# Kernel optimization log

Hardware: AMD Instinct MI355X
Metric: run time of the kernel (lower is better)

Reference implementation:

```python
"""One hybrid decoder layer with three parallel causal token-mixer branches.

The branches are a short gated convolution, forgetting attention and memory
cross-attention. They are merged by per-channel sigmoid gates and followed by
a squared-ReLU MLP.

Inputs:
  x   (BATCH, SEQ, D_MODEL)          residual stream
  mem (BATCH, MEM_TOKENS, D_MODEL)   fixed memory tokens
  plus the learned parameters built in setup_inputs().
Output: (BATCH, SEQ, D_MODEL)
"""
import math
import jax, jax.numpy as jnp
from jax import lax

D_MODEL = 2048
BATCH = 2
SEQ = 4096
DEPTH = 1

EPS = 1e-6
BLOCK_Q = 128
CONV_WIDTH = D_MODEL // 2
CONV_TAPS = 3
FOX_HEAD_DIM = 128
FOX_HEADS = (D_MODEL // 2) // FOX_HEAD_DIM
FOX_WIDTH = FOX_HEADS * FOX_HEAD_DIM
MEM_TOKENS = 256
MEM_HEADS = 4
MEM_HEAD_DIM = (D_MODEL // 2) // MEM_HEADS
MEM_WIDTH = MEM_HEADS * MEM_HEAD_DIM
N_BRANCHES = 3
D_FF = 4 * D_MODEL
IN_COLS = 3 * CONV_WIDTH + 3 * FOX_WIDTH + FOX_HEADS + MEM_WIDTH + N_BRANCHES * D_MODEL


def _rms(x, g):
    xf = x.astype(jnp.float32)
    y = xf * lax.rsqrt(jnp.mean(xf * xf, axis=-1, keepdims=True) + EPS)
    return (y * g.astype(jnp.float32)).astype(x.dtype)


def _causal_dwconv(u, w):
    s = u.shape[1]
    up = jnp.pad(u, ((0, 0), (CONV_TAPS - 1, 0), (0, 0)))
    y = w[0] * up[:, 0:s]
    for i in range(1, CONV_TAPS):
        y = y + w[i] * up[:, i:i + s]
    return y


def _forgetting_attention(q, k, v, log_f):
    b, s, h, d = q.shape
    nb = s // BLOCK_Q
    c = jnp.cumsum(log_f, axis=1).transpose(0, 2, 1)
    qh = q.transpose(0, 2, 1, 3)
    kh = k.transpose(0, 2, 1, 3)
    vh = v.transpose(0, 2, 1, 3)
    q_blocks = qh.reshape(b, h, nb, BLOCK_Q, d).transpose(2, 0, 1, 3, 4)
    c_blocks = c.reshape(b, h, nb, BLOCK_Q).transpose(2, 0, 1, 3)
    pos_blocks = jnp.arange(s).reshape(nb, BLOCK_Q)
    kpos = jnp.arange(s)
    scale = 1.0 / math.sqrt(d)

    def one_block(args):
        qb, cb, pb = args
        logits = jnp.einsum('bhqd,bhkd->bhqk', qb, kh,
                            preferred_element_type=jnp.float32) * scale
        logits = logits + (cb[..., None] - c[:, :, None, :])
        logits = jnp.where(pb[:, None] >= kpos[None, :], logits, -jnp.inf)
        p = jax.nn.softmax(logits, axis=-1)
        return jnp.einsum('bhqk,bhkd->bhqd', p.astype(vh.dtype), vh)

    out = lax.map(one_block, (q_blocks, c_blocks, pos_blocks))
    return out.transpose(1, 0, 3, 2, 4).reshape(b, s, h * d)


def _memory_attention(qm, mem, mem_norm_g, w_mem_kv, mem_q_g, mem_k_g):
    b, s, _, _ = qm.shape
    m = mem.shape[1]
    kv = _rms(mem, mem_norm_g) @ w_mem_kv
    km = kv[..., :MEM_WIDTH].reshape(b, m, MEM_HEADS, MEM_HEAD_DIM)
    vm = kv[..., MEM_WIDTH:].reshape(b, m, MEM_HEADS, MEM_HEAD_DIM)
    qm = _rms(qm, mem_q_g)
    km = _rms(km, mem_k_g)
    logits = jnp.einsum('bshd,bmhd->bhsm', qm, km,
                        preferred_element_type=jnp.float32) / math.sqrt(MEM_HEAD_DIM)
    p = jax.nn.softmax(logits, axis=-1)
    out = jnp.einsum('bhsm,bmhd->bshd', p.astype(vm.dtype), vm)
    return out.reshape(b, s, MEM_WIDTH)


def setup_inputs(seed: int = 0) -> dict:
    key = jax.random.key(seed)
    ks = jax.random.split(key, 20)
    f32 = jnp.float32

    def nrm(k, shape, fan_in):
        return jax.random.normal(k, shape, f32) * (fan_in ** -0.5)

    def gain(k, n):
        return 1.0 + 0.02 * jax.random.normal(k, (n,), f32)

    return {
        "x": jax.random.normal(ks[0], (BATCH, SEQ, D_MODEL), f32),
        "mem": jax.random.normal(ks[1], (BATCH, MEM_TOKENS, D_MODEL), f32),
        "norm1_g": gain(ks[2], D_MODEL),
        "w_in": nrm(ks[3], (D_MODEL, IN_COLS), D_MODEL),
        "b_f": jax.random.uniform(ks[4], (FOX_HEADS,), f32, minval=1.0, maxval=4.0),
        "conv_w": nrm(ks[5], (CONV_TAPS, CONV_WIDTH), CONV_TAPS),
        "fox_q_g": gain(ks[6], FOX_HEAD_DIM),
        "fox_k_g": gain(ks[7], FOX_HEAD_DIM),
        "mem_norm_g": gain(ks[8], D_MODEL),
        "w_mem_kv": nrm(ks[9], (D_MODEL, 2 * MEM_WIDTH), D_MODEL),
        "mem_q_g": gain(ks[10], MEM_HEAD_DIM),
        "mem_k_g": gain(ks[11], MEM_HEAD_DIM),
        "w_conv_out": nrm(ks[12], (CONV_WIDTH, D_MODEL), CONV_WIDTH),
        "w_fox_out": nrm(ks[13], (FOX_WIDTH, D_MODEL), FOX_WIDTH),
        "w_mem_out": nrm(ks[14], (MEM_WIDTH, D_MODEL), MEM_WIDTH),
        "w_out": nrm(ks[15], (D_MODEL, D_MODEL), D_MODEL),
        "norm2_g": gain(ks[16], D_MODEL),
        "w_up": nrm(ks[17], (D_MODEL, D_FF), D_MODEL),
        "w_down": nrm(ks[18], (D_FF, D_MODEL), D_FF),
    }


def reference(x, mem, norm1_g, w_in, b_f, conv_w, fox_q_g, fox_k_g, mem_norm_g,
              w_mem_kv, mem_q_g, mem_k_g, w_conv_out, w_fox_out, w_mem_out,
              w_out, norm2_g, w_up, w_down):
    b, s, _ = x.shape
    for _layer in range(DEPTH):
        h = _rms(x, norm1_g)
        proj = h @ w_in
        o = 0
        conv_bg = proj[..., o:o + CONV_WIDTH]; o += CONV_WIDTH
        conv_cg = proj[..., o:o + CONV_WIDTH]; o += CONV_WIDTH
        conv_v = proj[..., o:o + CONV_WIDTH]; o += CONV_WIDTH
        fq = proj[..., o:o + FOX_WIDTH]; o += FOX_WIDTH
        fk = proj[..., o:o + FOX_WIDTH]; o += FOX_WIDTH
        fv = proj[..., o:o + FOX_WIDTH]; o += FOX_WIDTH
        f_logit = proj[..., o:o + FOX_HEADS]; o += FOX_HEADS
        mq = proj[..., o:o + MEM_WIDTH]; o += MEM_WIDTH
        gate_logit = proj[..., o:o + N_BRANCHES * D_MODEL]

        y_conv = conv_bg * _causal_dwconv(conv_cg * conv_v, conv_w)
        o_conv = y_conv @ w_conv_out

        fq = _rms(fq.reshape(b, s, FOX_HEADS, FOX_HEAD_DIM), fox_q_g)
        fk = _rms(fk.reshape(b, s, FOX_HEADS, FOX_HEAD_DIM), fox_k_g)
        fv = fv.reshape(b, s, FOX_HEADS, FOX_HEAD_DIM)
        log_f = jax.nn.log_sigmoid(f_logit.astype(jnp.float32) + b_f.astype(jnp.float32))
        o_fox = _forgetting_attention(fq, fk, fv, log_f) @ w_fox_out

        mq = mq.reshape(b, s, MEM_HEADS, MEM_HEAD_DIM)
        o_mem = _memory_attention(mq, mem, mem_norm_g, w_mem_kv, mem_q_g, mem_k_g) @ w_mem_out

        g = jax.nn.sigmoid(gate_logit).reshape(b, s, N_BRANCHES, D_MODEL)
        merged = g[:, :, 0] * o_conv + g[:, :, 1] * o_fox + g[:, :, 2] * o_mem
        x = x + merged @ w_out

        h2 = _rms(x, norm2_g)
        x = x + jnp.square(jax.nn.relu(h2 @ w_up)) @ w_down
    return x
```

## Files before the change

### kernel.hip

```cpp
#include <hip/hip_runtime.h>
#include <hip/hip_bf16.h>
#include <cstdio>
#include <cstdint>

typedef unsigned short bf16_t;
typedef short bf16x8 __attribute__((ext_vector_type(8)));
typedef float f32x4 __attribute__((ext_vector_type(4)));
typedef float f32x16 __attribute__((ext_vector_type(16)));
typedef unsigned u32x4 __attribute__((ext_vector_type(4)));
typedef unsigned u32x2 __attribute__((ext_vector_type(2)));

constexpr int BATCH = 2, SEQ = 4096, DM = 2048, M = BATCH * SEQ;
constexpr int CW = 1024, FH = 8, FD = 128, MT = 256, MH = 4, MD = 256, DFF = 8192;
constexpr int IN_COLS = 13320, OC_FL = 6144;
constexpr int NPACK = 13312;
constexpr int PJ = 7168;
constexpr int PC_BG = 0, PC_CG = 1024, PC_V = 2048, PC_FQ = 3072, PC_FK = 4096, PC_FV = 5120, PC_MQ = 6144;
constexpr int NG = 6144;
constexpr float EPS = 1e-6f;
constexpr float LOG2E = 1.4426950408889634f;
constexpr float C2F = 0.08838834764831845f * LOG2E;
constexpr float C2M = 0.0625f * LOG2E;

constexpr size_t MiB = 1u << 20;
constexpr size_t WS_CTL = 0;
constexpr size_t WS_WIN = 1 * MiB;
constexpr size_t WS_WC = 61 * MiB;
constexpr size_t WS_WOUT = 73 * MiB;
constexpr size_t WS_WUP = 81 * MiB;
constexpr size_t WS_WDN = 113 * MiB;
constexpr size_t WS_HB = 145 * MiB;
constexpr size_t WS_PROJ = 179 * MiB;
constexpr size_t WS_GATES = 291 * MiB;
constexpr size_t WS_KV = 387 * MiB;
constexpr size_t WS_VMT = 389 * MiB;
constexpr size_t WS_PM = 390 * MiB;
constexpr size_t WS_LF = 406 * MiB;
constexpr size_t WS_NCK = WS_LF + 256 * 1024;
constexpr size_t WS_SSP = 407 * MiB;
constexpr size_t WS_END = 408 * MiB;
constexpr size_t WS_MERGED = WS_WIN;
constexpr size_t WS_U = WS_PROJ;
constexpr size_t WS_X1B = WS_HB;

__device__ __forceinline__ float bf2f(bf16_t v) { return __uint_as_float(((unsigned)v) << 16); }
__device__ __forceinline__ bf16_t f2bf(float f) { unsigned u = __float_as_uint(f); return (bf16_t)((u + 0x7fffu + ((u >> 16) & 1u)) >> 16); }
__device__ __forceinline__ unsigned pk2(float lo, float hi) { return (unsigned)f2bf(lo) | ((unsigned)f2bf(hi) << 16); }
__device__ __forceinline__ float wave_sum(float v) {
#pragma unroll
    for (int o = 1; o < 64; o <<= 1) v += __shfl_xor(v, o);
    return v;
}
__device__ __forceinline__ float wave_max(float v) {
#pragma unroll
    for (int o = 1; o < 64; o <<= 1) v = fmaxf(v, __shfl_xor(v, o));
    return v;
}
__device__ __forceinline__ void unpack8(u32x4 w, float* v) {
    v[0] = __uint_as_float(w.x << 16); v[1] = __uint_as_float(w.x & 0xffff0000u);
    v[2] = __uint_as_float(w.y << 16); v[3] = __uint_as_float(w.y & 0xffff0000u);
    v[4] = __uint_as_float(w.z << 16); v[5] = __uint_as_float(w.z & 0xffff0000u);
    v[6] = __uint_as_float(w.w << 16); v[7] = __uint_as_float(w.w & 0xffff0000u);
}
__device__ __forceinline__ u32x4 pack8f(const float* v) { u32x4 w; w.x = pk2(v[0], v[1]); w.y = pk2(v[2], v[3]); w.z = pk2(v[4], v[5]); w.w = pk2(v[6], v[7]); return w; }

__device__ __forceinline__ void elem_scan(int bh, int tid, const float* __restrict__ lf, float* __restrict__ nck, __attribute__((address_space(3))) float* xs) {
    const int b = bh >> 3, h = bh & 7, lane = tid & 63, wave = tid >> 6;
    const float* src = lf + ((size_t)b * SEQ + 8 * tid) * 8 + h;
    float v[8];
#pragma unroll
    for (int e = 0; e < 8; ++e) v[e] = src[e * 8];
    float s = 0.f;
#pragma unroll
    for (int e = 0; e < 8; ++e) { s += v[e]; v[e] = s; }
    float incl = s;
#pragma unroll
    for (int o = 1; o < 64; o <<= 1) { const float n = __shfl_up(incl, o); if (lane >= o) incl += n; }
    if (lane == 63) xs[wave] = incl;
    __syncthreads();
    float off = incl - s;
    for (int w = 0; w < wave; ++w) off += xs[w];
    f32x4 o0, o1;
#pragma unroll
    for (int e = 0; e < 4; ++e) { o0[e] = -(off + v[e]) * LOG2E; o1[e] = -(off + v[4 + e]) * LOG2E; }
    float* dst = nck + (size_t)bh * SEQ + 8 * tid;
    *(f32x4*)dst = o0; *(f32x4*)(dst + 4) = o1;
}

namespace pg8 {
#define PG8_LAS __attribute__((address_space(3)))
constexpr int BM = 256, BK = 64, HALF = 128, HTB = HALF * BK * 2, STAGE_BYTES = 8 * HTB, NXCD = 8, WGM = 4;
__host__ __device__ __forceinline__ int lds_byte(int r, int c) { const int st = (r >> 4) * 2 + (c >> 5), rr = r & 15, cc = c & 31, ob = rr * 64 + cc * 2; return st * 1024 + (ob ^ (((ob >> 9) & 1) << 5)); }
__host__ __device__ __forceinline__ void stage_rc(int b, int& R, int& C) { const int st = b / 1024, sb = b % 1024, swz = sb ^ (((sb >> 9) & 1) << 5); R = (st >> 1) * 16 + swz / 64; C = (st & 1) * 32 + (swz % 64) / 2; }
__host__ __device__ __forceinline__ int perm32(int rho) { const int n = rho >> 4, i = rho & 15; return 8 * (i >> 2) + 4 * n + (i & 3); }
struct Unit { unsigned A, B; int pm, pn, seg; };
typedef __amdgpu_buffer_rsrc_t Rsrc;
__device__ __forceinline__ void tile_of(int L, int nM, int nN, int& pm, int& pn) {
    const int nwg = nM * nN; int wgid = L;
    { const int q = nwg / NXCD, r = nwg % NXCD, xcd = wgid % NXCD, off = wgid / NXCD; wgid = (xcd < r ? xcd * (q + 1) : r * (q + 1) + (xcd - r) * q) + off; }
    const int nig = WGM * nN, gid = wgid / nig, fm = gid * WGM, gsz = (nM - fm) < WGM ? (nM - fm) : WGM;
    pm = fm + ((wgid % nig) % gsz); pn = (wgid % nig) / gsz;
}
__device__ __forceinline__ unsigned cvt_pk_bf16(float lo, float hi) { unsigned r; asm volatile("v_cvt_pk_bf16_f32 %0, %1, %2" : "=v"(r) : "v"(lo), "v"(hi)); return r; }
template <class Epi, class Sched, bool ALIGN_EPI = true, bool SP2 = true, bool PEEL = false>
__device__ __forceinline__ void gemm_phase(unsigned char* wsb, PG8_LAS unsigned char* lds, const int lda, const int ldb, const int K, const Sched& S, const Epi& E) {
    int tid_ = threadIdx.x; asm volatile("" : "+v"(tid_));
    asm volatile("" : "+s"(wsb));
    const Rsrc rs = __builtin_amdgcn_make_buffer_rsrc((void*)wsb, 0, -1, 0x00020000);
    const int tid = tid_, wid = __builtin_amdgcn_readfirstlane(tid >> 6), lane = tid & 63, wr = wid >> 2, wc = wid & 3, fr = lane & 15, fq = lane >> 4;
    const int nt = K / BK;
    unsigned voffA[2], voffB[2];
#pragma unroll
    for (int i = 0; i < 2; ++i) { int R, C; stage_rc(tid * 16 + i * 8192, R, C); const int Rb = (R & ~31) + perm32(R & 31);
        voffA[i] = (unsigned)(R * lda + C) * 2u; voffB[i] = (unsigned)(Rb * ldb + C) * 2u; }
    const unsigned kstep = (unsigned)(BK * 2);
    const unsigned hstepA = (unsigned)HALF * lda * 2, hstepB = (unsigned)HALF * ldb * 2;
    const unsigned ldsw = (unsigned)wid * 1024u;
    const int aoff = lds_byte(wr * 64 + fr, fq * 8), boff = lds_byte(wc * 32 + fr, fq * 8);
#define PG8_SA(b, h) (((b) * 2 + (h)) * HTB)
#define PG8_SB(b, h) ((4 + (b) * 2 + (h)) * HTB)
#define PG8_STAGE(bufoff, soff, voff) do { _Pragma("unroll") for (int _i = 0; _i < 2; ++_i) \
// ... 164 lines not shown
                for (int m = 0; m < 4; ++m) { const int rl = ai * HALF + wr * 64 + m * 16 + fr;
                    const f32x4 t0 = *(PG8_LAS const f32x4*)(X + rl * 8), t1 = *(PG8_LAS const f32x4*)(X + rl * 8 + 4);
                    float s0 = (t0[0] + t0[1]) + (t0[2] + t0[3]), s1 = (t1[0] + t1[1]) + (t1[2] + t1[3]);
                    if (kind == 3) { s0 += s1; s1 = s0; }
                    const float r0 = rsqrtf(s0 * inv + EPS), r1 = rsqrtf(s1 * inv + EPS);
                    bf16_t* rowp = base + (size_t)(row0 + ai * HALF + m * 16) * ldc + col0;
#pragma unroll
                    for (int bj = 0; bj < 2; ++bj) { const float r = bj ? r1 : r0; const f32x4 v0 = acc[ai][bj][m][0] * g[bj][0] * r, v1 = acc[ai][bj][m][1] * g[bj][1] * r;
                        u32x4 w; w.x = cvt_pk_bf16(v0[0], v0[1]); w.y = cvt_pk_bf16(v0[2], v0[3]); w.z = cvt_pk_bf16(v1[0], v1[1]); w.w = cvt_pk_bf16(v1[2], v1[3]);
                        *(u32x4*)(rowp + bj * HALF) = w; } }
            return;
        }
        const bool sig = kind == 1;
#pragma unroll
        for (int ai = 0; ai < 2; ++ai)
#pragma unroll
            for (int m = 0; m < 4; ++m) { bf16_t* rowp = base + (size_t)(row0 + ai * HALF + m * 16) * ldc + col0;
#pragma unroll
                for (int bj = 0; bj < 2; ++bj) { f32x4 v0 = acc[ai][bj][m][0], v1 = acc[ai][bj][m][1];
                    if (sig) {
#pragma unroll
                        for (int e = 0; e < 4; ++e) { v0[e] = __builtin_amdgcn_rcpf(1.f + __builtin_amdgcn_exp2f(-LOG2E * v0[e])); v1[e] = __builtin_amdgcn_rcpf(1.f + __builtin_amdgcn_exp2f(-LOG2E * v1[e])); } }
                    u32x4 w; w.x = cvt_pk_bf16(v0[0], v0[1]); w.y = cvt_pk_bf16(v0[2], v0[3]); w.z = cvt_pk_bf16(v1[0], v1[1]); w.w = cvt_pk_bf16(v1[2], v1[3]);
                    *(u32x4*)(rowp + bj * HALF) = w; } }
    } };
constexpr int P1_NTRI = BATCH * 17 * 4, P1_NPOOL = (M / BM) * ((NPACK - 3 * CW) / BM) + 16, P1_NUNITS = 3 * P1_NTRI + P1_NPOOL;
struct SchedP1 { unsigned hb, W; int G, c;
    __device__ __forceinline__ bool next(int i, Unit& u) const {
        constexpr int nM = M / BM, nN = (NPACK - 3 * CW) / BM, NMAIN = nM * nN;
        int p;
        if (i < 3) {
            if (c < P1_NTRI) { const int j = c & 3, q = c >> 2, b = q / 17, ti = q - 17 * b;
                u.pm = b * SEQ + (ti < 16 ? 254 * ti : SEQ - BM); u.pn = (i == 0 ? 4 : (i == 1 ? 8 : 0)) + j; u.seg = i == 0 ? 0 : 3 + i;
                u.A = hb + (unsigned)u.pm * DM * 2; u.B = W + (unsigned)u.pn * BM * DM * 2; return true; }
            p = i * (G - P1_NTRI) + (c - P1_NTRI);
        } else p = 3 * (G - P1_NTRI) + (i - 3) * G + c;
        if (p >= 16 + NMAIN) return false;
        if (p >= 16) { int pm, pn; tile_of(p - 16, nM, nN, pm, pn); u.pm = pm * BM; u.pn = pn + 3 * CW / BM; u.seg = 0; u.A = hb + (unsigned)u.pm * DM * 2; u.B = W + (unsigned)u.pn * BM * DM * 2; return true; }
        const int r = p;
        const int b = r >> 3, hm = r & 3;
        if ((r & 4) == 0) { u.seg = 1; u.pm = b * MT; u.pn = hm; u.A = hb + (unsigned)(M + b * MT) * DM * 2; u.B = W + (unsigned)(NPACK + hm * MD) * DM * 2; }
        else { u.seg = 2; u.pm = 0; u.pn = b * MH + hm; u.A = W + (unsigned)(NPACK + MH * MD + hm * MD) * DM * 2; u.B = hb + (unsigned)(M + b * MT) * DM * 2; }
        return true; } };

struct EpiP3 { const bf16_t* gates; bf16_t* tmp; bf16_t* merged;
    __device__ __forceinline__ void operator()(Acc& acc, const Unit& u, int wr, int wc, int fr, int fq, PG8_LAS unsigned char*) const {
        asm volatile("" : "+v"(fr), "+v"(fq));
        const int row0 = u.pm * BM + wr * 64 + fr, col0 = u.pn * BM + wc * 32 + 8 * fq;
#pragma unroll
        for (int ai = 0; ai < 2; ++ai) { u32x4 Gq[4][2], Tq[4][2];
#pragma unroll
            for (int m = 0; m < 4; ++m)
#pragma unroll
                for (int bj = 0; bj < 2; ++bj) { const size_t row = (size_t)(row0 + ai * HALF + m * 16); const int col = col0 + bj * HALF;
                    Gq[m][bj] = *(const u32x4*)(gates + row * NG + u.seg * DM + col); if (u.seg > 0) Tq[m][bj] = *(const u32x4*)(tmp + row * DM + col); }
#pragma unroll
            for (int m = 0; m < 4; ++m)
#pragma unroll
                for (int bj = 0; bj < 2; ++bj) { const size_t row = (size_t)(row0 + ai * HALF + m * 16); const int col = col0 + bj * HALF;
                    float g[8]; unpack8(Gq[m][bj], g);
                    f32x4 v0 = acc[ai][bj][m][0], v1 = acc[ai][bj][m][1];
#pragma unroll
                    for (int e = 0; e < 4; ++e) { v0[e] *= g[e]; v1[e] *= g[4 + e]; }
                    if (u.seg > 0) { float t[8]; unpack8(Tq[m][bj], t);
#pragma unroll
                        for (int e = 0; e < 4; ++e) { v0[e] += t[e]; v1[e] += t[4 + e]; } }
                    u32x4 w; w.x = cvt_pk_bf16(v0[0], v0[1]); w.y = cvt_pk_bf16(v0[2], v0[3]); w.z = cvt_pk_bf16(v1[0], v1[1]); w.w = cvt_pk_bf16(v1[2], v1[3]);
                    if (u.seg < 2) *(u32x4*)(tmp + row * DM + col) = w; else *(u32x4*)(merged + row * DM + col) = w; }
            asm volatile("" ::: "memory"); }
    } };
struct SchedP3 { unsigned proj, Wc; int G, c;
    __device__ __forceinline__ bool next(int i, Unit& u) const {
        const int ti = i / 2, seg = 1 + (i - 2 * ti), L = ti * G + c; constexpr int nM = M / BM, nN = DM / BM;
        if (L >= nM * nN) return false;
        tile_of(L, nM, nN, u.pm, u.pn); u.seg = seg;
        const int acol = seg == 0 ? PC_BG : (seg == 1 ? PC_FQ : PC_MQ);
        u.A = proj + ((unsigned)u.pm * BM * PJ + acol) * 2; u.B = Wc + ((unsigned)seg * DM * 1024 + (unsigned)u.pn * BM * 1024) * 2; return true; } };

struct SchedG { unsigned A, B; int lda, ldb, nM, nN, G, c;
    __device__ __forceinline__ bool next(int i, Unit& u) const {
        const int L = i * G + c; if (L >= nM * nN) return false;
        tile_of(L, nM, nN, u.pm, u.pn); u.seg = 0; u.A = A + (unsigned)u.pm * BM * lda * 2; u.B = B + (unsigned)u.pn * BM * ldb * 2; return true; } };

struct EpiP4 { const float* x; bf16_t* x1b; float* ssp;
    __device__ __forceinline__ void operator()(Acc& acc, const Unit& u, int wr, int wc, int fr, int fq, PG8_LAS unsigned char*) const {
        asm volatile("" : "+v"(fr), "+v"(fq));
        const int row0 = u.pm * BM + wr * 64 + fr, col0 = u.pn * BM + wc * 32 + 8 * fq;
#pragma unroll
        for (int ai = 0; ai < 2; ++ai)
#pragma unroll
            for (int mh = 0; mh < 2; ++mh) { f32x4 X[2][2][2];
#pragma unroll
                for (int m2 = 0; m2 < 2; ++m2)
#pragma unroll
                    for (int bj = 0; bj < 2; ++bj) { const size_t off = (size_t)(row0 + ai * HALF + (mh * 2 + m2) * 16) * DM + col0 + bj * HALF; X[m2][bj][0] = *(const f32x4*)(x + off); X[m2][bj][1] = *(const f32x4*)(x + off + 4); }
#pragma unroll
                for (int m2 = 0; m2 < 2; ++m2) { const int m = mh * 2 + m2; const size_t row = (size_t)(row0 + ai * HALF + m * 16); float s = 0.f;
#pragma unroll
                    for (int bj = 0; bj < 2; ++bj) { const size_t off = row * DM + col0 + bj * HALF;
                        const f32x4 v0 = acc[ai][bj][m][0] + X[m2][bj][0], v1 = acc[ai][bj][m][1] + X[m2][bj][1];
                        u32x4 w; w.x = cvt_pk_bf16(v0[0], v0[1]); w.y = cvt_pk_bf16(v0[2], v0[3]); w.z = cvt_pk_bf16(v1[0], v1[1]); w.w = cvt_pk_bf16(v1[2], v1[3]);
                        *(u32x4*)(x1b + off) = w;
                        s += (v0[0] * v0[0] + v0[1] * v0[1]) + (v0[2] * v0[2] + v0[3] * v0[3]) + (v1[0] * v1[0] + v1[1] * v1[1]) + (v1[2] * v1[2] + v1[3] * v1[3]); }
                    s += __shfl_xor(s, 16); s += __shfl_xor(s, 32);
                    if (fq == 0) ssp[row * 32 + u.pn * 4 + wc] = s; }
                asm volatile("" ::: "memory"); }
    } };
struct EpiP5 { const float* ssp; bf16_t* U;
    __device__ __forceinline__ void operator()(Acc& acc, const Unit& u, int wr, int wc, int fr, int fq, PG8_LAS unsigned char*) const {
        const int row0 = u.pm * BM + wr * 64 + fr, col0 = u.pn * BM + wc * 32 + 8 * fq;
#pragma unroll
        for (int ai = 0; ai < 2; ++ai)
#pragma unroll
            for (int m = 0; m < 4; ++m) { const size_t row = (size_t)(row0 + ai * HALF + m * 16);
                const f32x4 p0 = *(const f32x4*)(ssp + row * 32 + fq * 8), p1 = *(const f32x4*)(ssp + row * 32 + fq * 8 + 4);
                float s = (p0[0] + p0[1]) + (p0[2] + p0[3]) + (p1[0] + p1[1]) + (p1[2] + p1[3]);
                s += __shfl_xor(s, 16); s += __shfl_xor(s, 32);
                const float r = rsqrtf(s * (1.f / DM) + EPS);
#pragma unroll
                for (int bj = 0; bj < 2; ++bj) { f32x4 v0 = acc[ai][bj][m][0] * r, v1 = acc[ai][bj][m][1] * r;
#pragma unroll
                    for (int e = 0; e < 4; ++e) { v0[e] = fmaxf(v0[e], 0.f); v0[e] *= v0[e]; v1[e] = fmaxf(v1[e], 0.f); v1[e] *= v1[e]; }
                    u32x4 w; w.x = cvt_pk_bf16(v0[0], v0[1]); w.y = cvt_pk_bf16(v0[2], v0[3]); w.z = cvt_pk_bf16(v1[0], v1[1]); w.w = cvt_pk_bf16(v1[2], v1[3]);
                    *(u32x4*)(U + row * DFF + col0 + bj * HALF) = w; } }
    } };
struct EpiP6 { float* out; const bf16_t* x1b;
    __device__ __forceinline__ void operator()(Acc& acc, const Unit& u, int wr, int wc, int fr, int fq, PG8_LAS unsigned char*) const {
        asm volatile("" : "+v"(fr), "+v"(fq));
        const int row0 = u.pm * BM + wr * 64 + fr, col0 = u.pn * BM + wc * 32 + 8 * fq;
#pragma unroll
        for (int ai = 0; ai < 2; ++ai) { u32x4 Tq[4][2];
#pragma unroll
            for (int m = 0; m < 4; ++m)
#pragma unroll
                for (int bj = 0; bj < 2; ++bj) Tq[m][bj] = *(const u32x4*)(x1b + (size_t)(row0 + ai * HALF + m * 16) * DM + col0 + bj * HALF);
#pragma unroll
            for (int m = 0; m < 4; ++m)
#pragma unroll
                for (int bj = 0; bj < 2; ++bj) { const size_t off = (size_t)(row0 + ai * HALF + m * 16) * DM + col0 + bj * HALF;
                    float t[8]; unpack8(Tq[m][bj], t);
                    f32x4 v0 = acc[ai][bj][m][0], v1 = acc[ai][bj][m][1];
#pragma unroll
                    for (int e = 0; e < 4; ++e) { v0[e] += t[e]; v1[e] += t[4 + e]; }
                    *(f32x4*)(out + off) = v0; *(f32x4*)(out + off + 4) = v1; }
            asm volatile("" ::: "memory"); }
    } };
struct EpiMemS { bf16_t* PM;
    __device__ __forceinline__ void operator()(Acc& acc, const Unit& u, int wr, int wc, int fr, int fq, PG8_LAS unsigned char* lds) const {
        PG8_LAS float* X1 = (PG8_LAS float*)(lds + XCH_OFF); PG8_LAS float* X2 = X1 + 1024;
#pragma unroll
        for (int ai = 0; ai < 2; ++ai)
#pragma unroll
            for (int m = 0; m < 4; ++m) { float v = -INFINITY;
#pragma unroll
                for (int bj = 0; bj < 2; ++bj)
#pragma unroll
                    for (int n = 0; n < 2; ++n)
#pragma unroll
                        for (int e = 0; e < 4; ++e) v = fmaxf(v, acc[ai][bj][m][n][e]);
                v = fmaxf(v, __shfl_xor(v, 16)); v = fmaxf(v, __shfl_xor(v, 32));
                if (fq == 0) X1[(ai * HALF + wr * 64 + m * 16 + fr) * 4 + wc] = v; }
        asm volatile("s_waitcnt lgkmcnt(0)" ::: "memory"); __builtin_amdgcn_s_barrier(); asm volatile("" ::: "memory");
#pragma unroll
        for (int ai = 0; ai < 2; ++ai)
#pragma unroll
            for (int m = 0; m < 4; ++m) { const int rl = ai * HALF + wr * 64 + m * 16 + fr;
                const f32x4 t = *(PG8_LAS const f32x4*)(X1 + rl * 4); const float mx = fmaxf(fmaxf(t[0], t[1]), fmaxf(t[2], t[3]));
                float s = 0.f;
#pragma unroll
                for (int bj = 0; bj < 2; ++bj)
#pragma unroll
                    for (int n = 0; n < 2; ++n)
#pragma unroll
                        for (int e = 0; e < 4; ++e) { const float p = __builtin_amdgcn_exp2f(acc[ai][bj][m][n][e] - mx); acc[ai][bj][m][n][e] = p; s += p; }
                s += __shfl_xor(s, 16); s += __shfl_xor(s, 32);
                if (fq == 0) X2[rl * 4 + wc] = s; }
        asm volatile("s_waitcnt lgkmcnt(0)" ::: "memory"); __builtin_amdgcn_s_barrier(); asm volatile("" ::: "memory");
        const int row0 = u.pm * BM, col0 = u.seg * MT + wc * 32 + 8 * fq;
#pragma unroll
        for (int ai = 0; ai < 2; ++ai)
#pragma unroll
            for (int m = 0; m < 4; ++m) { const int rl = ai * HALF + wr * 64 + m * 16 + fr;
                const f32x4 t = *(PG8_LAS const f32x4*)(X2 + rl * 4); const float r = 1.f / ((t[0] + t[1]) + (t[2] + t[3]));
#pragma unroll
                for (int bj = 0; bj < 2; ++bj) { const f32x4 v0 = acc[ai][bj][m][0] * r, v1 = acc[ai][bj][m][1] * r;
                    u32x4 w; w.x = cvt_pk_bf16(v0[0], v0[1]); w.y = cvt_pk_bf16(v0[2], v0[3]); w.z = cvt_pk_bf16(v1[0], v1[1]); w.w = cvt_pk_bf16(v1[2], v1[3]);
                    *(u32x4*)(PM + (size_t)(row0 + rl) * 1024 + col0 + bj * HALF) = w; } }
    } };
struct EpiPlain { bf16_t* base; int ldc;
// ... 220 lines not shown
__device__ __forceinline__ XcdBarrier xcd_barrier_post(unsigned* bar, volatile LAS unsigned* st) {
    XcdBarrier b; b.bar = bar; b.x = xb_xcc_id(); b.st = st;
    if (threadIdx.x == 0) (void)xb_add(&bar[XB_XCNT(b.x)], 1u);
    return b;
}
__device__ __forceinline__ void xcd_barrier_complete(unsigned* bar, unsigned x, unsigned& nloc, unsigned& nx) {
    const unsigned G = gridDim.x * gridDim.y * gridDim.z;
    unsigned sum, cnt, mine, sp = 0u;
    for (;;) {
        sum = 0u; cnt = 0u; mine = 0u;
#pragma unroll
        for (unsigned j = 0; j < 16; ++j) { const unsigned c = xb_ld(&bar[XB_XCNT(j)]); sum += c; cnt += (c > 0u) ? 1u : 0u; mine = (j == x) ? c : mine; }
        if (sum == G) break;
        __builtin_amdgcn_s_sleep(1);
        if ((++sp & 255u) == 0u) { if (xb_ld(&bar[XB_TMO])) break; if (sp > XB_SPIN_CAP) { atomicAdd(&bar[XB_TMO], 1u); break; } }
    }
    nloc = mine > 0u ? mine : 1u; nx = cnt > 0u ? cnt : 1u;
}
__device__ __forceinline__ void xcd_barrier(const XcdBarrier& b) {
    asm volatile("s_waitcnt vmcnt(0)" ::: "memory");
    __syncthreads();
    if (threadIdx.x == 0) {
        unsigned* bar = b.bar;
        __builtin_amdgcn_s_waitcnt(0);
        unsigned nloc = b.st[0], nx = b.st[1];
        if (nloc == 0u) { xcd_barrier_complete(bar, b.x, nloc, nx); b.st[0] = nloc; b.st[1] = nx; }
        const unsigned old = xb_add(&bar[XB_XSUB(b.x)], 1u);
        const unsigned gen = old / nloc;
        if (old + 1u == (gen + 1u) * nloc) {
            __builtin_amdgcn_fence(__ATOMIC_RELEASE, "agent");
            asm volatile("s_waitcnt vmcnt(0)" ::: "memory");
            const unsigned og = xb_add(&bar[XB_TOP], 1u);
            const unsigned tg = og / nx;
            if (og + 1u == (tg + 1u) * nx) xb_add(&bar[XB_TOPGEN], 1u);
            else XB_SPIN(xb_ld(&bar[XB_TOPGEN]) == tg, bar);
            __builtin_amdgcn_fence(__ATOMIC_ACQUIRE, "agent");
            xb_add(&bar[XB_XGEN(b.x)], 1u);
            asm volatile("s_waitcnt vmcnt(0)" ::: "memory");
        } else {
            XB_SPIN(xb_ld(&bar[XB_XGEN(b.x)]) == gen, bar);
            __builtin_amdgcn_fence(__ATOMIC_ACQUIRE, "agent");
            asm volatile("s_waitcnt vmcnt(0)" ::: "memory");
        }
    }
    __syncthreads();
}

struct TrRegs { f32x4 v[16]; };
__device__ __forceinline__ void p0_tr_load(TrRegs& R, const float* __restrict__ W, int ldw, int nblk, int remap, int item, int lane) {
    const int kb = item / nblk, nb = item - kb * nblk, k0 = 64 * kb, n0 = 64 * nb;
    const int src0 = n0 + ((remap && n0 >= OC_FL) ? 8 : 0);
    const int kr = lane >> 4, nc = (lane & 15) * 4;
    const float* wp = W + (size_t)(k0 + 2 * kr) * ldw + src0 + nc;
#pragma unroll
    for (int i = 0; i < 8; ++i) { R.v[2 * i] = __builtin_nontemporal_load((const f32x4*)(wp + (size_t)(8 * i) * ldw)); R.v[2 * i + 1] = __builtin_nontemporal_load((const f32x4*)(wp + (size_t)(8 * i + 1) * ldw)); }
}
__device__ __forceinline__ void p0_tr_store(const TrRegs& R, int K, int nblk, const float* __restrict__ g, bf16_t* __restrict__ WT, int row_off, LAS unsigned* scr, int item, int lane) {
    const int kb = item / nblk, nb = item - kb * nblk, k0 = 64 * kb, n0 = 64 * nb;
    const int kr = lane >> 4, nc = (lane & 15) * 4;
#pragma unroll
    for (int i = 0; i < 8; ++i) {
        float g0 = 1.f, g1 = 1.f; if (g) { g0 = g[k0 + 8 * i + 2 * kr]; g1 = g[k0 + 8 * i + 2 * kr + 1]; }
        const int kp = 4 * i + kr;
#pragma unroll
        for (int e = 0; e < 4; ++e) scr[(nc + e) * 33 + kp] = pk2(R.v[2 * i][e] * g0, R.v[2 * i + 1][e] * g1);
    }
    asm volatile("s_waitcnt lgkmcnt(0)" ::: "memory");
    const int cch = lane & 7;
#pragma unroll
    for (int j = 0; j < 8; ++j) { const int n = (lane >> 3) + 8 * j; const LAS unsigned* s = scr + n * 33 + 4 * cch;
        u32x4 o; o.x = s[0]; o.y = s[1]; o.z = s[2]; o.w = s[3];
        *(u32x4*)(WT + (size_t)(row_off + n0 + n) * K + k0 + 8 * cch) = o; }
    asm volatile("s_waitcnt lgkmcnt(0)" ::: "memory");
}
__device__ __forceinline__ void p0_transpose_item(const float* __restrict__ W, int ldw, int K, int nblk, const float* __restrict__ g, bf16_t* __restrict__ WT, int row_off, int remap, LAS unsigned* scr, int item, int lane) {
    TrRegs R; p0_tr_load(R, W, ldw, nblk, remap, item, lane); p0_tr_store(R, K, nblk, g, WT, row_off, scr, item, lane);
}
struct RowRegs { f32x4 v[8]; };
__device__ __forceinline__ void p0_row_load(RowRegs& R, int row, int lane, const float* __restrict__ x, const float* __restrict__ mem) {
    const float* src = row < M ? x + (size_t)row * DM : mem + (size_t)(row - M) * DM;
#pragma unroll
    for (int j = 0; j < 8; ++j) R.v[j] = __builtin_nontemporal_load((const f32x4*)(src + 256 * j + 4 * lane));
}
__device__ __forceinline__ void p0_row_proc(const RowRegs& R, int row, int lane, const float* __restrict__ b_f, bf16_t* __restrict__ hb, float* __restrict__ lf, const LAS float* wfs) {
    const bool is_x = row < M;
    float ss = 0.f;
#pragma unroll
    for (int j = 0; j < 8; ++j) ss += R.v[j].x * R.v[j].x + R.v[j].y * R.v[j].y + R.v[j].z * R.v[j].z + R.v[j].w * R.v[j].w;
    ss = wave_sum(ss);
    const float r = rsqrtf(ss * (1.f / DM) + EPS);
    bf16_t* dst = hb + (size_t)row * DM;
#pragma unroll
    for (int j = 0; j < 8; ++j) { u32x2 w; w.x = pk2(R.v[j].x * r, R.v[j].y * r); w.y = pk2(R.v[j].z * r, R.v[j].w * r); *(u32x2*)(dst + 256 * j + 4 * lane) = w; }
    if (is_x) {
        float a[8] = {0.f, 0.f, 0.f, 0.f, 0.f, 0.f, 0.f, 0.f};
#pragma unroll
        for (int j = 0; j < 8; ++j)
#pragma unroll
            for (int e = 0; e < 4; ++e) {
                const float xv = R.v[j][e];
                const f32x4 w0 = *(const LAS f32x4*)(wfs + ((((j * 4 + e) * 2 + 0) * 64 + lane) * 4));
                const f32x4 w1 = *(const LAS f32x4*)(wfs + ((((j * 4 + e) * 2 + 1) * 64 + lane) * 4));
                a[0] += xv * w0.x; a[1] += xv * w0.y; a[2] += xv * w0.z; a[3] += xv * w0.w;
                a[4] += xv * w1.x; a[5] += xv * w1.y; a[6] += xv * w1.z; a[7] += xv * w1.w;
            }
#pragma unroll
        for (int cc = 0; cc < 8; ++cc) a[cc] = wave_sum(a[cc]);
        if (lane < 8) {
            float z = 0.f;
#pragma unroll
            for (int cc = 0; cc < 8; ++cc) z = (lane == cc) ? a[cc] : z;
            z = z * r + b_f[lane];
            const float ls = (z >= 0.f) ? -log1pf(expf(-z)) : z - log1pf(expf(z));
            lf[(size_t)row * 8 + lane] = ls;
        }
    }
}

struct Args { const float* in[19]; float* out; unsigned char* ws; int ph_lo, ph_hi; };
constexpr int NPH = 8;
__global__ void __launch_bounds__(NWAVES * 64, 2) mega(Args a) {
    extern __shared__ __attribute__((aligned(16))) unsigned char lds_raw[];
    PG8_LAS unsigned char* lds = (PG8_LAS unsigned char*)lds_raw;
    unsigned char* ws = a.ws;
    const int G = gridDim.x, c = blockIdx.x;
#define FRESH_TID() int tid = threadIdx.x; asm volatile("" : "+v"(tid)); const int lane = tid & 63; const int wave = __builtin_amdgcn_readfirstlane(tid >> 6); (void)lane; (void)wave;
    bf16_t* hb = (bf16_t*)(ws + WS_HB); bf16_t* proj = (bf16_t*)(ws + WS_PROJ); bf16_t* gates = (bf16_t*)(ws + WS_GATES); bf16_t* kv = (bf16_t*)(ws + WS_KV); bf16_t* vmT = (bf16_t*)(ws + WS_VMT); bf16_t* PM = (bf16_t*)(ws + WS_PM);
    float* lf = (float*)(ws + WS_LF); float* nck = (float*)(ws + WS_NCK);
    float* ssp = (float*)(ws + WS_SSP); bf16_t* merged = (bf16_t*)(ws + WS_MERGED); bf16_t* U = (bf16_t*)(ws + WS_U); bf16_t* x1b = (bf16_t*)(ws + WS_X1B);
    volatile LAS unsigned* MISC = (volatile LAS unsigned*)(lds + MISC_OFF);
    if (threadIdx.x < 32) MISC[threadIdx.x] = 0u;
    __syncthreads();
    const bool multi = (a.ph_hi - a.ph_lo) > 1;
    XcdBarrier bar; bar.bar = (unsigned*)(ws + WS_CTL); bar.x = 0; bar.st = nullptr;
    if (multi) bar = xcd_barrier_post((unsigned*)(ws + WS_CTL), MISC + 8);
#define IN(k) (a.ph_lo <= (k) && (k) < a.ph_hi)
#define SEAM(k) do { if (IN(k) && IN((k) + 1)) xcd_barrier(bar); } while (0)
    if (IN(0)) {
        FRESH_TID();
        const float* x = a.in[0]; const float* mem = a.in[1]; const float* g1 = a.in[2]; const float* w_in = a.in[3]; const float* b_f = a.in[4];
        __syncthreads();
        LAS float* wfs = (LAS float*)lds;
        const int gw = c * NWAVES + wave, ngw = G * NWAVES;
        RowRegs cur; int row = gw;
        if (row < M + BATCH * MT) p0_row_load(cur, row, lane, x, mem);
        { f32x4 wa[4], wb[4]; float gg[4];
#pragma unroll
          for (int e = 0; e < 4; ++e) { const int k = 4 * tid + e; const float* p = w_in + (size_t)k * IN_COLS + OC_FL; wa[e] = *(const f32x4*)p; wb[e] = *(const f32x4*)(p + 4); gg[e] = g1[k]; }
          const int j = tid >> 6, l = tid & 63;
#pragma unroll
          for (int e = 0; e < 4; ++e) { *(LAS f32x4*)(wfs + ((((j * 4 + e) * 2 + 0) * 64 + l) * 4)) = wa[e] * gg[e]; *(LAS f32x4*)(wfs + ((((j * 4 + e) * 2 + 1) * 64 + l) * 4)) = wb[e] * gg[e]; } }
        __syncthreads();
        while (row < M + BATCH * MT) {
            RowRegs nxt; const int nrow = row + ngw;
            if (nrow < M + BATCH * MT) p0_row_load(nxt, nrow, lane, x, mem);
            p0_row_proc(cur, row, lane, b_f, hb, lf, wfs);
            cur = nxt; row = nrow;
        }
        __syncthreads();
        LAS unsigned* scr = (LAS unsigned*)(lds + wave * 8448);
        constexpr int I_IN = (DM / 64) * (NPACK / 64), I_KV = (DM / 64) * (2048 / 64), I_C3 = 3 * (1024 / 64) * (DM / 64), I_O = (DM / 64) * (DM / 64);
        constexpr int NITEMS = I_IN + I_KV + I_C3 + I_O;
#define P0_DESC(r, src, ldw, nb, rm, K, gi, dst, ro, it) do { \
            if ((r) < I_IN) { src = 3; ldw = IN_COLS; nb = NPACK / 64; rm = 1; K = DM; gi = 2; dst = WS_WIN; ro = 0; it = (r); } \
            else if ((r) < I_IN + I_KV) { src = 9; ldw = 2048; nb = 2048 / 64; rm = 0; K = DM; gi = 8; dst = WS_WIN; ro = NPACK; it = (r) - I_IN; } \
            else if ((r) < I_IN + I_KV + I_C3) { const int s_ = ((r) - I_IN - I_KV) / (I_C3 / 3); src = 12 + s_; ldw = DM; nb = DM / 64; rm = 0; K = 1024; gi = -1; dst = WS_WC + (size_t)s_ * DM * 1024 * 2; ro = 0; it = (r) - I_IN - I_KV - s_ * (I_C3 / 3); } \
            else { src = 15; ldw = DM; nb = DM / 64; rm = 0; K = DM; gi = -1; dst = WS_WOUT; ro = 0; it = (r) - I_IN - I_KV - I_C3; } } while (0)
        {
            struct P0D { int src, ld, nb, rm, K, gi, ro, it; size_t dst; };
            TrRegs cur_t; int it = gw; P0D dc{3, IN_COLS, NPACK / 64, 1, DM, 2, 0, 0, WS_WIN}, dn = dc;
            if (it < NITEMS) { P0_DESC(it, dc.src, dc.ld, dc.nb, dc.rm, dc.K, dc.gi, dc.dst, dc.ro, dc.it); p0_tr_load(cur_t, a.in[dc.src], dc.ld, dc.nb, dc.rm, dc.it, lane); }
#pragma unroll 1
            while (it < NITEMS) {
                TrRegs nxt_t; const int nit = it + ngw;
                if (nit < NITEMS) { P0_DESC(nit, dn.src, dn.ld, dn.nb, dn.rm, dn.K, dn.gi, dn.dst, dn.ro, dn.it); p0_tr_load(nxt_t, a.in[dn.src], dn.ld, dn.nb, dn.rm, dn.it, lane); }
                p0_tr_store(cur_t, dc.K, dc.nb, dc.gi >= 0 ? a.in[dc.gi] : nullptr, (bf16_t*)(ws + dc.dst), dc.ro, scr, dc.it, lane);
                cur_t = nxt_t; it = nit; dc = dn;
            }
        }
#undef P0_DESC
    }
    SEAM(0);
    if (IN(1)) { pg8::SchedP1 S{(unsigned)WS_HB, (unsigned)WS_WIN, G, c}; pg8::EpiP1 E{proj, gates, kv, vmT, a.in[6], a.in[7], a.in[10], a.in[11], a.in[5]}; pg8::gemm_phase<pg8::EpiP1, pg8::SchedP1, true, true, true>(ws, lds, DM, DM, DM, S, E);
        constexpr int NUNITS1 = pg8::P1_NUNITS;
        const int nfull = NUNITS1 % G;
        if (nfull == 0 || c >= nfull) {
            FRESH_TID();
            const int f = nfull ? c - nfull : c, nf = nfull ? G - nfull : G;
            for (int bh = f; bh < BATCH * FH; bh += nf) { elem_scan(bh, tid, lf, nck, (LAS float*)(lds + pg8::XCH_OFF)); __syncthreads(); }
            LAS unsigned* scr = (LAS unsigned*)(lds + wave * 8448);
            constexpr int I_ALL = (DM / 64) * (DFF / 64);
#define TC_DESC(r, src, ldw, K, nblk, g, dst, it) do { src = 17; ldw = DFF; K = DM; nblk = DFF / 64; g = 1; dst = WS_WUP; it = (r); } while (0)
            struct TcD { int src, ld, K, nb, g, it; size_t dst; };
            const int stride = nf * NWAVES;
            TrRegs t0, t1, t2; TcD d0{12, DM, 1024, DM / 64, 0, 0, WS_WC}, d1 = d0, d2 = d0;
            int r0 = f * NWAVES + wave, r1 = r0 + stride, r2 = r1 + stride;
            if (r0 < I_ALL) { TC_DESC(r0, d0.src, d0.ld, d0.K, d0.nb, d0.g, d0.dst, d0.it); p0_tr_load(t0, a.in[d0.src], d0.ld, d0.nb, 0, d0.it, lane); }
            if (r1 < I_ALL) { TC_DESC(r1, d1.src, d1.ld, d1.K, d1.nb, d1.g, d1.dst, d1.it); p0_tr_load(t1, a.in[d1.src], d1.ld, d1.nb, 0, d1.it, lane); }
#pragma unroll 1
            while (r0 < I_ALL) {
                if (r2 < I_ALL) { TC_DESC(r2, d2.src, d2.ld, d2.K, d2.nb, d2.g, d2.dst, d2.it); p0_tr_load(t2, a.in[d2.src], d2.ld, d2.nb, 0, d2.it, lane); }
                p0_tr_store(t0, d0.K, d0.nb, d0.g ? a.in[16] : nullptr, (bf16_t*)(ws + d0.dst), 0, scr, d0.it, lane);
                t0 = t1; d0 = d1; r0 = r1; t1 = t2; d1 = d2; r1 = r2; r2 += stride;
            }
#undef TC_DESC
        }
    }
    SEAM(1);
    if (IN(3)) {
        constexpr int Q_FOX = 256, Q_CONV = Q_FOX + 256, Q_MEM = Q_CONV + 128, Q_END = Q_MEM + 256;
        unsigned* qctr = (unsigned*)(ws + WS_CTL) + 4096;
#pragma unroll 1
        for (;;) {
            __syncthreads();
            int moff = MISC_OFF + 64; asm volatile("" : "+s"(moff));
            volatile LAS unsigned* mbox = (volatile LAS unsigned*)(lds + moff);
            if (threadIdx.x == 0) *mbox = atomicAdd(qctr, 1u);
            __syncthreads();
            const int it = __builtin_amdgcn_readfirstlane((int)*mbox);
            if (it >= Q_END) break;
            if (it < Q_FOX) fox::phase_item((FLAS char*)lds, proj, nck, a.in[6], a.in[7], it & 15, 15 - (it >> 4));
            else if (it < Q_CONV) { const int L = it - Q_FOX; pg8::Unit u; u.pm = L >> 3; u.pn = L & 7; u.seg = 0;
                u.A = (unsigned)WS_PROJ + ((unsigned)u.pm * 256 * PJ + PC_BG) * 2; u.B = (unsigned)WS_WC + (unsigned)u.pn * 256 * 1024 * 2;
                pg8::SchedOne S{u}; pg8::EpiP3 E{gates, (bf16_t*)a.out, merged}; pg8::gemm_phase(ws, lds, PJ, 1024, 1024, S, E); }
            else if (it < Q_MEM) { const int f = it - Q_CONV, b = f >> 6, hm = (f >> 4) & 3, qb = f & 15;
                { pg8::Unit u; u.pm = b * 16 + qb; u.pn = 0; u.seg = hm;
                  u.A = (unsigned)WS_PROJ + ((unsigned)u.pm * 256 * PJ + PC_MQ + hm * MD) * 2; u.B = (unsigned)WS_KV + ((unsigned)b * MT * 2048 + hm * MD) * 2;
                  pg8::SchedOne S{u}; pg8::EpiMemS E{PM}; pg8::gemm_phase(ws, lds, PJ, 2048, MD, S, E); }
                { pg8::Unit u; u.pm = b * 16 + qb; u.pn = 0; u.seg = hm;
                  u.A = (unsigned)WS_PM + ((unsigned)u.pm * 256 * 1024 + hm * MT) * 2; u.B = (unsigned)WS_VMT + (unsigned)(b * MH + hm) * MD * MT * 2;
                  pg8::SchedOne S{u}; pg8::EpiPlain E{proj + PC_MQ + hm * MD, PJ}; pg8::gemm_phase(ws, lds, 1024, MT, MT, S, E); } }
            else { FRESH_TID();
                LAS unsigned* scr = (LAS unsigned*)(lds + wave * 8448);
                const int i0 = (it - Q_MEM) * 16 + wave * 2;
                TrRegs ta, tb; p0_tr_load(ta, a.in[18], DM, DM / 64, 0, i0, lane); p0_tr_load(tb, a.in[18], DM, DM / 64, 0, i0 + 1, lane);
                p0_tr_store(ta, DFF, DM / 64, nullptr, (bf16_t*)(ws + WS_WDN), 0, scr, i0, lane); p0_tr_store(tb, DFF, DM / 64, nullptr, (bf16_t*)(ws + WS_WDN), 0, scr, i0 + 1, lane); }
        }
    }
    SEAM(3);
    if (IN(4)) { pg8::SchedP3 S{(unsigned)WS_PROJ, (unsigned)WS_WC, G, c}; pg8::EpiP3 E{gates, (bf16_t*)a.out, merged}; pg8::gemm_phase(ws, lds, PJ, 1024, 1024, S, E); }
    SEAM(4);
    if (IN(5)) { pg8::SchedG S{(unsigned)WS_MERGED, (unsigned)WS_WOUT, DM, DM, M / 256, DM / 256, G, c}; pg8::EpiP4 E{a.in[0], x1b, ssp}; pg8::gemm_phase(ws, lds, DM, DM, DM, S, E); }
    SEAM(5);
    if (IN(6)) { pg8::SchedG S{(unsigned)WS_X1B, (unsigned)WS_WUP, DM, DM, M / 256, DFF / 256, G, c}; pg8::EpiP5 E{ssp, U}; pg8::gemm_phase<pg8::EpiP5, pg8::SchedG, true, true, true>(ws, lds, DM, DM, DM, S, E); }
    SEAM(6);
    if (IN(7)) { pg8::SchedG S{(unsigned)WS_U, (unsigned)WS_WDN, DFF, DFF, M / 256, DM / 256, G, c}; pg8::EpiP6 E{a.out, x1b}; pg8::gemm_phase(ws, lds, DFF, DFF, DFF, S, E); }
#undef IN
#undef SEAM
}

#ifndef N_LAUNCHES
#define N_LAUNCHES 1
#endif
extern "C" void kernel_launch(void* const* d_in, const int* in_sizes, int n_in, void* d_out, int out_size, void* d_ws, size_t ws_size, hipStream_t stream) {
    if (n_in != 19 || in_sizes[0] != M * DM || out_size != M * DM || ws_size < WS_END) {
        fprintf(stderr, "kernel_launch: unexpected shapes (n_in %d, in0 %d, out %d, ws %zu < %zu)\n", n_in, n_in > 0 ? in_sizes[0] : -1, out_size, ws_size, (size_t)WS_END); return; }
    static bool attr = false; static int grid = 256;
    if (!attr) { attr = true;
        if (hipFuncSetAttribute((const void*)mega, hipFuncAttributeMaxDynamicSharedMemorySize, LDS_BYTES) != hipSuccess) fprintf(stderr, "kernel_launch: hipFuncSetAttribute(mega) failed\n");
        int dev = 0, cus = 0; if (hipGetDevice(&dev) == hipSuccess && hipDeviceGetAttribute(&cus, hipDeviceAttributeMultiprocessorCount, dev) == hipSuccess && cus > 0) grid = cus; }
    if (grid < pg8::P1_NTRI) { fprintf(stderr, "kernel_launch: grid %d < %d conv-branch unit triples\n", grid, pg8::P1_NTRI); return; }
    Args ka{}; for (int i = 0; i < 19; ++i) ka.in[i] = (const float*)d_in[i]; ka.out = (float*)d_out; ka.ws = (unsigned char*)d_ws;
    if (N_LAUNCHES == 1) {
        (void)hipMemsetAsync((char*)d_ws + WS_CTL, 0, 65536, stream);
        ka.ph_lo = 0; ka.ph_hi = NPH; hipLaunchKernelGGL(mega, dim3(grid), dim3(NWAVES * 64), LDS_BYTES, stream, ka);
    } else {
        for (int p = 0; p < NPH; ++p) { ka.ph_lo = p; ka.ph_hi = p + 1; hipLaunchKernelGGL(mega, dim3(grid), dim3(NWAVES * 64), LDS_BYTES, stream, ka); }
    }
}
```

Before: 1.089 ms.

## Rebuild residual from normalized bf16 rows and defer conv/out weight transposes

Phase 0 now stores each row's RMS value. The out-projection epilogue rebuilds the residual from the already-resident bf16 normalized activations times that value, instead of reading the fp32 input x. This halves the epilogue's residual read traffic, but the residual is now carried at bf16 precision rather than fp32. The conv and out-projection weight transposes also move from phase 0 into the phase-2 window alongside the w_up transpose, overlapping them with the forget-gate scan. This shortens the critical first phase.

```diff
diff --git a/kernel.hip b/kernel.hip
--- a/kernel.hip
+++ b/kernel.hip
@@ -37,6 +37,7 @@
 constexpr size_t WS_PM = 390 * MiB;
 constexpr size_t WS_LF = 406 * MiB;
 constexpr size_t WS_NCK = WS_LF + 256 * 1024;
+constexpr size_t WS_RV = WS_LF + 512 * 1024;
 constexpr size_t WS_SSP = 407 * MiB;
 constexpr size_t WS_END = 408 * MiB;
 constexpr size_t WS_MERGED = WS_WIN;
@@ -367,29 +368,29 @@
         const int L = i * G + c; if (L >= nM * nN) return false;
         tile_of(L, nM, nN, u.pm, u.pn); u.seg = 0; u.A = A + (unsigned)u.pm * BM * lda * 2; u.B = B + (unsigned)u.pn * BM * ldb * 2; return true; } };
 
-struct EpiP4 { const float* x; bf16_t* x1b; float* ssp;
+struct EpiP4 { const float* rv; bf16_t* x1b; float* ssp;
     __device__ __forceinline__ void operator()(Acc& acc, const Unit& u, int wr, int wc, int fr, int fq, PG8_LAS unsigned char*) const {
         asm volatile("" : "+v"(fr), "+v"(fq));
         const int row0 = u.pm * BM + wr * 64 + fr, col0 = u.pn * BM + wc * 32 + 8 * fq;
 #pragma unroll
-        for (int ai = 0; ai < 2; ++ai)
-#pragma unroll
-            for (int mh = 0; mh < 2; ++mh) { f32x4 X[2][2][2];
-#pragma unroll
-                for (int m2 = 0; m2 < 2; ++m2)
-#pragma unroll
-                    for (int bj = 0; bj < 2; ++bj) { const size_t off = (size_t)(row0 + ai * HALF + (mh * 2 + m2) * 16) * DM + col0 + bj * HALF; X[m2][bj][0] = *(const f32x4*)(x + off); X[m2][bj][1] = *(const f32x4*)(x + off + 4); }
-#pragma unroll
-                for (int m2 = 0; m2 < 2; ++m2) { const int m = mh * 2 + m2; const size_t row = (size_t)(row0 + ai * HALF + m * 16); float s = 0.f;
-#pragma unroll
-                    for (int bj = 0; bj < 2; ++bj) { const size_t off = row * DM + col0 + bj * HALF;
-                        const f32x4 v0 = acc[ai][bj][m][0] + X[m2][bj][0], v1 = acc[ai][bj][m][1] + X[m2][bj][1];
-                        u32x4 w; w.x = cvt_pk_bf16(v0[0], v0[1]); w.y = cvt_pk_bf16(v0[2], v0[3]); w.z = cvt_pk_bf16(v1[0], v1[1]); w.w = cvt_pk_bf16(v1[2], v1[3]);
-                        *(u32x4*)(x1b + off) = w;
-                        s += (v0[0] * v0[0] + v0[1] * v0[1]) + (v0[2] * v0[2] + v0[3] * v0[3]) + (v1[0] * v1[0] + v1[1] * v1[1]) + (v1[2] * v1[2] + v1[3] * v1[3]); }
-                    s += __shfl_xor(s, 16); s += __shfl_xor(s, 32);
-                    if (fq == 0) ssp[row * 32 + u.pn * 4 + wc] = s; }
-                asm volatile("" ::: "memory"); }
+        for (int ai = 0; ai < 2; ++ai) { u32x4 Hq[4][2]; float rr[4];
+#pragma unroll
+            for (int m = 0; m < 4; ++m) { const size_t row = (size_t)(row0 + ai * HALF + m * 16); rr[m] = rv[row];
+#pragma unroll
+                for (int bj = 0; bj < 2; ++bj) Hq[m][bj] = *(const u32x4*)(x1b + row * DM + col0 + bj * HALF); }
+#pragma unroll
+            for (int m = 0; m < 4; ++m) { const size_t row = (size_t)(row0 + ai * HALF + m * 16); float s = 0.f;
+#pragma unroll
+                for (int bj = 0; bj < 2; ++bj) { float h[8]; unpack8(Hq[m][bj], h);
+                    f32x4 v0 = acc[ai][bj][m][0], v1 = acc[ai][bj][m][1];
+#pragma unroll
+                    for (int e = 0; e < 4; ++e) { v0[e] += h[e] * rr[m]; v1[e] += h[4 + e] * rr[m]; }
+                    u32x4 w; w.x = cvt_pk_bf16(v0[0], v0[1]); w.y = cvt_pk_bf16(v0[2], v0[3]); w.z = cvt_pk_bf16(v1[0], v1[1]); w.w = cvt_pk_bf16(v1[2], v1[3]);
+                    *(u32x4*)(x1b + row * DM + col0 + bj * HALF) = w;
+                    s += (v0[0] * v0[0] + v0[1] * v0[1]) + (v0[2] * v0[2] + v0[3] * v0[3]) + (v1[0] * v1[0] + v1[1] * v1[1]) + (v1[2] * v1[2] + v1[3] * v1[3]); }
+                s += __shfl_xor(s, 16); s += __shfl_xor(s, 32);
+                if (fq == 0) ssp[row * 32 + u.pn * 4 + wc] = s; }
+            asm volatile("" ::: "memory"); }
     } };
 struct EpiP5 { const float* ssp; bf16_t* U;
     __device__ __forceinline__ void operator()(Acc& acc, const Unit& u, int wr, int wc, int fr, int fq, PG8_LAS unsigned char*) const {
@@ -776,13 +777,14 @@
 #pragma unroll
     for (int j = 0; j < 8; ++j) R.v[j] = __builtin_nontemporal_load((const f32x4*)(src + 256 * j + 4 * lane));
 }
-__device__ __forceinline__ void p0_row_proc(const RowRegs& R, int row, int lane, const float* __restrict__ b_f, bf16_t* __restrict__ hb, float* __restrict__ lf, const LAS float* wfs) {
+__device__ __forceinline__ void p0_row_proc(const RowRegs& R, int row, int lane, const float* __restrict__ b_f, bf16_t* __restrict__ hb, float* __restrict__ lf, float* __restrict__ rv, const LAS float* wfs) {
     const bool is_x = row < M;
     float ss = 0.f;
 #pragma unroll
     for (int j = 0; j < 8; ++j) ss += R.v[j].x * R.v[j].x + R.v[j].y * R.v[j].y + R.v[j].z * R.v[j].z + R.v[j].w * R.v[j].w;
     ss = wave_sum(ss);
     const float r = rsqrtf(ss * (1.f / DM) + EPS);
+    if (is_x && lane == 0) rv[row] = sqrtf(ss * (1.f / DM) + EPS);
     bf16_t* dst = hb + (size_t)row * DM;
 #pragma unroll
     for (int j = 0; j < 8; ++j) { u32x2 w; w.x = pk2(R.v[j].x * r, R.v[j].y * r); w.y = pk2(R.v[j].z * r, R.v[j].w * r); *(u32x2*)(dst + 256 * j + 4 * lane) = w; }
@@ -848,31 +850,24 @@
         while (row < M + BATCH * MT) {
             RowRegs nxt; const int nrow = row + ngw;
             if (nrow < M + BATCH * MT) p0_row_load(nxt, nrow, lane, x, mem);
-            p0_row_proc(cur, row, lane, b_f, hb, lf, wfs);
+            p0_row_proc(cur, row, lane, b_f, hb, lf, (float*)(ws + WS_RV), wfs);
             cur = nxt; row = nrow;
         }
         __syncthreads();
         LAS unsigned* scr = (LAS unsigned*)(lds + wave * 8448);
-        constexpr int I_IN = (DM / 64) * (NPACK / 64), I_KV = (DM / 64) * (2048 / 64), I_C3 = 3 * (1024 / 64) * (DM / 64), I_O = (DM / 64) * (DM / 64);
-        constexpr int NITEMS = I_IN + I_KV + I_C3 + I_O;
-#define P0_DESC(r, src, ldw, nb, rm, K, gi, dst, ro, it) do { \
-            if ((r) < I_IN) { src = 3; ldw = IN_COLS; nb = NPACK / 64; rm = 1; K = DM; gi = 2; dst = WS_WIN; ro = 0; it = (r); } \
-            else if ((r) < I_IN + I_KV) { src = 9; ldw = 2048; nb = 2048 / 64; rm = 0; K = DM; gi = 8; dst = WS_WIN; ro = NPACK; it = (r) - I_IN; } \
-            else if ((r) < I_IN + I_KV + I_C3) { const int s_ = ((r) - I_IN - I_KV) / (I_C3 / 3); src = 12 + s_; ldw = DM; nb = DM / 64; rm = 0; K = 1024; gi = -1; dst = WS_WC + (size_t)s_ * DM * 1024 * 2; ro = 0; it = (r) - I_IN - I_KV - s_ * (I_C3 / 3); } \
-            else { src = 15; ldw = DM; nb = DM / 64; rm = 0; K = DM; gi = -1; dst = WS_WOUT; ro = 0; it = (r) - I_IN - I_KV - I_C3; } } while (0)
+        bf16_t* WinT = (bf16_t*)(ws + WS_WIN);
+        constexpr int I_IN = (DM / 64) * (NPACK / 64), I_KV = (DM / 64) * (2048 / 64);
+        constexpr int NITEMS = I_IN + I_KV;
         {
-            struct P0D { int src, ld, nb, rm, K, gi, ro, it; size_t dst; };
-            TrRegs cur_t; int it = gw; P0D dc{3, IN_COLS, NPACK / 64, 1, DM, 2, 0, 0, WS_WIN}, dn = dc;
-            if (it < NITEMS) { P0_DESC(it, dc.src, dc.ld, dc.nb, dc.rm, dc.K, dc.gi, dc.dst, dc.ro, dc.it); p0_tr_load(cur_t, a.in[dc.src], dc.ld, dc.nb, dc.rm, dc.it, lane); }
-#pragma unroll 1
+            TrRegs cur_t; int it = gw;
+            if (it < NITEMS) { if (it < I_IN) p0_tr_load(cur_t, w_in, IN_COLS, NPACK / 64, 1, it, lane); else p0_tr_load(cur_t, a.in[9], 2048, 2048 / 64, 0, it - I_IN, lane); }
             while (it < NITEMS) {
                 TrRegs nxt_t; const int nit = it + ngw;
-                if (nit < NITEMS) { P0_DESC(nit, dn.src, dn.ld, dn.nb, dn.rm, dn.K, dn.gi, dn.dst, dn.ro, dn.it); p0_tr_load(nxt_t, a.in[dn.src], dn.ld, dn.nb, dn.rm, dn.it, lane); }
-                p0_tr_store(cur_t, dc.K, dc.nb, dc.gi >= 0 ? a.in[dc.gi] : nullptr, (bf16_t*)(ws + dc.dst), dc.ro, scr, dc.it, lane);
-                cur_t = nxt_t; it = nit; dc = dn;
+                if (nit < NITEMS) { if (nit < I_IN) p0_tr_load(nxt_t, w_in, IN_COLS, NPACK / 64, 1, nit, lane); else p0_tr_load(nxt_t, a.in[9], 2048, 2048 / 64, 0, nit - I_IN, lane); }
+                if (it < I_IN) p0_tr_store(cur_t, DM, NPACK / 64, g1, WinT, 0, scr, it, lane); else p0_tr_store(cur_t, DM, 2048 / 64, a.in[8], WinT, NPACK, scr, it - I_IN, lane);
+                cur_t = nxt_t; it = nit;
             }
         }
-#undef P0_DESC
     }
     SEAM(0);
     if (IN(1)) { pg8::SchedP1 S{(unsigned)WS_HB, (unsigned)WS_WIN, G, c}; pg8::EpiP1 E{proj, gates, kv, vmT, a.in[6], a.in[7], a.in[10], a.in[11], a.in[5]}; pg8::gemm_phase<pg8::EpiP1, pg8::SchedP1, true, true, true>(ws, lds, DM, DM, DM, S, E);
@@ -883,8 +878,11 @@
             const int f = nfull ? c - nfull : c, nf = nfull ? G - nfull : G;
             for (int bh = f; bh < BATCH * FH; bh += nf) { elem_scan(bh, tid, lf, nck, (LAS float*)(lds + pg8::XCH_OFF)); __syncthreads(); }
             LAS unsigned* scr = (LAS unsigned*)(lds + wave * 8448);
-            constexpr int I_ALL = (DM / 64) * (DFF / 64);
-#define TC_DESC(r, src, ldw, K, nblk, g, dst, it) do { src = 17; ldw = DFF; K = DM; nblk = DFF / 64; g = 1; dst = WS_WUP; it = (r); } while (0)
+            constexpr int I_C3 = 3 * (1024 / 64) * (DM / 64), I_O = (DM / 64) * (DM / 64), I_UP = (DM / 64) * (DFF / 64), I_ALL = I_C3 + I_O + I_UP;
+#define TC_DESC(r, src, ldw, K, nblk, g, dst, it) do { \
+                if ((r) < I_C3) { const int s_ = (r) / (I_C3 / 3); src = 12 + s_; ldw = DM; K = 1024; nblk = DM / 64; g = 0; dst = WS_WC + (size_t)s_ * DM * 1024 * 2; it = (r) - s_ * (I_C3 / 3); } \
+                else if ((r) < I_C3 + I_O) { src = 15; ldw = DM; K = DM; nblk = DM / 64; g = 0; dst = WS_WOUT; it = (r) - I_C3; } \
+                else { src = 17; ldw = DFF; K = DM; nblk = DFF / 64; g = 1; dst = WS_WUP; it = (r) - I_C3 - I_O; } } while (0)
             struct TcD { int src, ld, K, nb, g, it; size_t dst; };
             const int stride = nf * NWAVES;
             TrRegs t0, t1, t2; TcD d0{12, DM, 1024, DM / 64, 0, 0, WS_WC}, d1 = d0, d2 = d0;
@@ -934,7 +932,7 @@
     SEAM(3);
     if (IN(4)) { pg8::SchedP3 S{(unsigned)WS_PROJ, (unsigned)WS_WC, G, c}; pg8::EpiP3 E{gates, (bf16_t*)a.out, merged}; pg8::gemm_phase(ws, lds, PJ, 1024, 1024, S, E); }
     SEAM(4);
-    if (IN(5)) { pg8::SchedG S{(unsigned)WS_MERGED, (unsigned)WS_WOUT, DM, DM, M / 256, DM / 256, G, c}; pg8::EpiP4 E{a.in[0], x1b, ssp}; pg8::gemm_phase(ws, lds, DM, DM, DM, S, E); }
+    if (IN(5)) { pg8::SchedG S{(unsigned)WS_MERGED, (unsigned)WS_WOUT, DM, DM, M / 256, DM / 256, G, c}; pg8::EpiP4 E{(const float*)(ws + WS_RV), x1b, ssp}; pg8::gemm_phase(ws, lds, DM, DM, DM, S, E); }
     SEAM(5);
     if (IN(6)) { pg8::SchedG S{(unsigned)WS_X1B, (unsigned)WS_WUP, DM, DM, M / 256, DFF / 256, G, c}; pg8::EpiP5 E{ssp, U}; pg8::gemm_phase<pg8::EpiP5, pg8::SchedG, true, true, true>(ws, lds, DM, DM, DM, S, E); }
     SEAM(6);
```

New measurement: 1.082 ms (median of 2 runs). Within noise of the previous version (-0.7%).
